# Performance work log

Measured on AMD Instinct MI355X. Metric: run time of the kernel, lower is better.

## Reference

```python
"""Hybrid bidirectional encoder block (Hymba-style parallel head groups).

Inputs:  x (BATCH, SEQ, D_MODEL) float32 plus learned parameters (per-layer tensors stacked on a leading DEPTH axis).
Output:  (BATCH, SEQ, D_MODEL).

Per layer (sandwich RMSNorm around every sub-layer):
  h += 1/2 * post(SwiGLU_1(pre(h)))                      macaron half-step FFN
  a  = pre(h); [q|k|v|u] = a @ W_in                       single combined input projection
  o_na = 2-D neighbourhood attention(q,k,v) + meta keys   8 heads x 64
  o_s5 = bidirectional S5 (32 groups x 16 ch, 64-dim complex state each) + GLU
  h += post([norm(o_na) | norm(o_s5)] @ W_out)
  h += 1/2 * post(SwiGLU_2(pre(h)))                      macaron half-step FFN
  h  = RMSNorm(h)                                         Conformer block-final norm
16 learned meta tokens are prepended before the first layer and dropped at the end.
"""
import math
import jax, jax.numpy as jnp
from jax import lax
import numpy as np

D_MODEL = 1024
BATCH = 8
SEQ = 2048
DEPTH = 1

N_META = 16
GRID_W = 64
NA_WIDTH = D_MODEL // 2
S5_WIDTH = D_MODEL - NA_WIDTH
MIX_WIDTH = NA_WIDTH + S5_WIDTH
NA_HEAD_DIM = 64
NA_HEADS = NA_WIDTH // NA_HEAD_DIM
NA_KH_MAX = 8
NA_KW = 16
S5_GROUP = 16
S5_GROUPS = S5_WIDTH // S5_GROUP
S5_STATE = 64
D_FF = ((8 * D_MODEL // 3 + 127) // 128) * 128
RMS_EPS = 1e-6
DT_MIN = 1e-3
DT_MAX = 1e-1
NEG_INF = -1e30


def rms_norm(x, g):
    xf = x.astype(jnp.float32)
    y = xf * lax.rsqrt(jnp.mean(xf * xf, axis=-1, keepdims=True) + RMS_EPS)
    return (y * g.astype(jnp.float32)).astype(x.dtype)


def swiglu(x, w_gate, w_up, w_down):
    return (jax.nn.silu(x @ w_gate) * (x @ w_up)) @ w_down


def _ssm_combine(e1, e2):
    a1, b1 = e1
    a2, b2 = e2
    return a1 * a2, a2 * b1 + b2


def s5_mixer(u, lam_re, lam_im, log_dt, b_re, b_im, c_re, c_im, d_skip, w_glu, b_glu):
    """u: (B, L, S5_WIDTH). Per direction arrays have leading axis 2 (0 = forward, 1 = backward)."""
    f32 = jnp.float32
    bsz, length, _ = u.shape
    uf = u.astype(f32).reshape(bsz, length, S5_GROUPS, S5_GROUP)
    uc = uf.astype(jnp.complex64)
    y = uf * d_skip.astype(f32).reshape(S5_GROUPS, S5_GROUP)
    for direction in range(2):
        lam = lax.complex(lam_re[direction].astype(f32), lam_im[direction].astype(f32))
        dt = jnp.exp(log_dt[direction].astype(f32))[:, None]
        lam_bar = jnp.exp(lam * dt)
        b = lax.complex(b_re[direction].astype(f32), b_im[direction].astype(f32))
        b_bar = ((lam_bar - 1.0) / lam)[..., None] * b
        bu = jnp.einsum('blgh,gph->blgp', uc, b_bar)
        a = jnp.broadcast_to(lam_bar, bu.shape)
        _, states = lax.associative_scan(_ssm_combine, (a, bu), axis=1, reverse=(direction == 1))
        y = y + jnp.einsum('blgp,ghp->blgh', jnp.real(states), c_re[direction].astype(f32)) \
              - jnp.einsum('blgp,ghp->blgh', jnp.imag(states), c_im[direction].astype(f32))
    y = jax.nn.gelu(y.reshape(bsz, length, S5_WIDTH))
    y = y * jax.nn.sigmoid(y @ w_glu.astype(f32) + b_glu.astype(f32))
    return y.astype(u.dtype)


def neighbourhood_attention(q, k, v, rpb):
    """q, k, v: (B, L, NA_HEADS, NA_HEAD_DIM) with L = N_META + n_tok; rpb: (NA_HEADS, 2*KH_MAX-1, 2*KW-1)."""
    f32 = jnp.float32
    bsz, length = q.shape[0], q.shape[1]
    n_tok = length - N_META
    rows = n_tok // GRID_W
    kh = min(NA_KH_MAX, rows)
    kw = NA_KW
    scale = NA_HEAD_DIM ** -0.5
    qm, qt = q[:, :N_META], q[:, N_META:]
    km, kt = k[:, :N_META], k[:, N_META:]
    vm, vt = v[:, :N_META], v[:, N_META:]

    r = np.arange(rows)
    row_start = np.clip(r - kh // 2, 0, rows - kh)
    row_idx = row_start[:, None] + np.arange(kh)[None, :]
    c = np.arange(GRID_W)
    col_start = np.clip(c - kw // 2, 0, GRID_W - kw)
    col_in = (c[None, :] >= col_start[:, None]) & (c[None, :] < col_start[:, None] + kw)
    dr = row_idx - r[:, None] + NA_KH_MAX - 1
    dc = np.clip(c[None, :] - c[:, None] + kw - 1, 0, 2 * kw - 2)
    bias = rpb.astype(f32)[:, dr[:, None, :, None], dc[None, :, None, :]]
    bias = jnp.where(jnp.asarray(col_in)[None, None, :, None, :], bias, NEG_INF)
    bias = bias.reshape(NA_HEADS, rows, GRID_W, kh * GRID_W)

    qg = qt.reshape(bsz, rows, GRID_W, NA_HEADS, NA_HEAD_DIM)
    kg = kt.reshape(bsz, rows, GRID_W, NA_HEADS, NA_HEAD_DIM)
    vg = vt.reshape(bsz, rows, GRID_W, NA_HEADS, NA_HEAD_DIM)
    kb = jnp.take(kg, row_idx, axis=1).reshape(bsz, rows, kh * GRID_W, NA_HEADS, NA_HEAD_DIM)
    vb = jnp.take(vg, row_idx, axis=1).reshape(bsz, rows, kh * GRID_W, NA_HEADS, NA_HEAD_DIM)

    s_loc = jnp.einsum('brqhd,brkhd->bhrqk', qg, kb, preferred_element_type=f32) * scale + bias
    s_meta = jnp.einsum('brqhd,bmhd->bhrqm', qg, km, preferred_element_type=f32) * scale
    p = jax.nn.softmax(jnp.concatenate([s_loc, s_meta], axis=-1), axis=-1)
    p_loc, p_meta = p[..., :kh * GRID_W], p[..., kh * GRID_W:]
    o_tok = jnp.einsum('bhrqk,brkhd->brqhd', p_loc.astype(v.dtype), vb) \
          + jnp.einsum('bhrqm,bmhd->brqhd', p_meta.astype(v.dtype), vm)
    o_tok = o_tok.reshape(bsz, n_tok, NA_HEADS, NA_HEAD_DIM)

    s_mm = jnp.einsum('bqhd,bmhd->bhqm', qm, km, preferred_element_type=f32) * scale
    o_meta = jnp.einsum('bhqm,bmhd->bqhd', jax.nn.softmax(s_mm, axis=-1).astype(v.dtype), vm)
    return jnp.concatenate([o_meta, o_tok], axis=1).reshape(bsz, length, NA_WIDTH)


def setup_inputs(seed: int = 0) -> dict:
    key = jax.random.key(seed)
    ks = iter(jax.random.split(key, 40))
    f32 = jnp.float32

    def nrm(shape, scale):
        return jax.random.normal(next(ks), shape, f32) * scale

    def gain(shape):
        return 1.0 + 0.02 * jax.random.normal(next(ks), shape, f32)

    L = DEPTH
    n_idx = jnp.arange(S5_STATE, dtype=f32)
    inp = {}
    inp['x'] = nrm((BATCH, SEQ, D_MODEL), 1.0)
    inp['meta_tokens'] = nrm((N_META, D_MODEL), 1.0)
    inp['ffn1_pre_g'] = gain((L, D_MODEL))
    inp['ffn1_post_g'] = gain((L, D_MODEL))
    inp['ffn1_w_gate'] = nrm((L, D_MODEL, D_FF), D_MODEL ** -0.5)
    inp['ffn1_w_up'] = nrm((L, D_MODEL, D_FF), D_MODEL ** -0.5)
    inp['ffn1_w_down'] = nrm((L, D_FF, D_MODEL), D_FF ** -0.5)
    inp['mix_pre_g'] = gain((L, D_MODEL))
    inp['w_in'] = nrm((L, D_MODEL, 3 * NA_WIDTH + S5_WIDTH), D_MODEL ** -0.5)
    inp['na_rpb'] = nrm((L, NA_HEADS, 2 * NA_KH_MAX - 1, 2 * NA_KW - 1), 0.05)
    inp['s5_lam_re'] = -0.5 + nrm((L, 2, S5_GROUPS, S5_STATE), 0.01)
    inp['s5_lam_im'] = math.pi * n_idx + nrm((L, 2, S5_GROUPS, S5_STATE), 0.01)
    inp['s5_log_dt'] = jax.random.uniform(next(ks), (L, 2, S5_GROUPS), f32, math.log(DT_MIN), math.log(DT_MAX))
    inp['s5_b_re'] = nrm((L, 2, S5_GROUPS, S5_STATE, S5_GROUP), (0.5 / S5_GROUP) ** 0.5)
    inp['s5_b_im'] = nrm((L, 2, S5_GROUPS, S5_STATE, S5_GROUP), (0.5 / S5_GROUP) ** 0.5)
    inp['s5_c_re'] = nrm((L, 2, S5_GROUPS, S5_GROUP, S5_STATE), (0.5 / S5_STATE) ** 0.5)
    inp['s5_c_im'] = nrm((L, 2, S5_GROUPS, S5_GROUP, S5_STATE), (0.5 / S5_STATE) ** 0.5)
    inp['s5_d'] = nrm((L, S5_WIDTH), 1.0)
    inp['s5_w_glu'] = nrm((L, S5_WIDTH, S5_WIDTH), S5_WIDTH ** -0.5)
    inp['s5_b_glu'] = nrm((L, S5_WIDTH), 0.02)
    inp['na_out_g'] = gain((L, NA_WIDTH))
    inp['s5_out_g'] = gain((L, S5_WIDTH))
    inp['w_out'] = nrm((L, MIX_WIDTH, D_MODEL), MIX_WIDTH ** -0.5)
    inp['mix_post_g'] = gain((L, D_MODEL))
    inp['ffn2_pre_g'] = gain((L, D_MODEL))
    inp['ffn2_post_g'] = gain((L, D_MODEL))
    inp['ffn2_w_gate'] = nrm((L, D_MODEL, D_FF), D_MODEL ** -0.5)
    inp['ffn2_w_up'] = nrm((L, D_MODEL, D_FF), D_MODEL ** -0.5)
    inp['ffn2_w_down'] = nrm((L, D_FF, D_MODEL), D_FF ** -0.5)
    inp['final_g'] = gain((L, D_MODEL))
    return inp


def reference(x, meta_tokens, ffn1_pre_g, ffn1_post_g, ffn1_w_gate, ffn1_w_up, ffn1_w_down,
              mix_pre_g, w_in, na_rpb, s5_lam_re, s5_lam_im, s5_log_dt, s5_b_re, s5_b_im,
              s5_c_re, s5_c_im, s5_d, s5_w_glu, s5_b_glu, na_out_g, s5_out_g, w_out, mix_post_g,
              ffn2_pre_g, ffn2_post_g, ffn2_w_gate, ffn2_w_up, ffn2_w_down, final_g):
    bsz = x.shape[0]
    meta = jnp.broadcast_to(meta_tokens.astype(x.dtype)[None], (bsz, N_META, D_MODEL))
    h = jnp.concatenate([meta, x], axis=1)
    length = h.shape[1]
    for i in range(DEPTH):
        f = swiglu(rms_norm(h, ffn1_pre_g[i]), ffn1_w_gate[i], ffn1_w_up[i], ffn1_w_down[i])
        h = h + 0.5 * rms_norm(f, ffn1_post_g[i])
        a = rms_norm(h, mix_pre_g[i])
        proj = a @ w_in[i]
        q = proj[..., :NA_WIDTH].reshape(bsz, length, NA_HEADS, NA_HEAD_DIM)
        k = proj[..., NA_WIDTH:2 * NA_WIDTH].reshape(bsz, length, NA_HEADS, NA_HEAD_DIM)
        v = proj[..., 2 * NA_WIDTH:3 * NA_WIDTH].reshape(bsz, length, NA_HEADS, NA_HEAD_DIM)
        u = proj[..., 3 * NA_WIDTH:]
        o_na = neighbourhood_attention(q, k, v, na_rpb[i])
        o_s5 = s5_mixer(u, s5_lam_re[i], s5_lam_im[i], s5_log_dt[i], s5_b_re[i], s5_b_im[i],
                        s5_c_re[i], s5_c_im[i], s5_d[i], s5_w_glu[i], s5_b_glu[i])
        mix = jnp.concatenate([rms_norm(o_na, na_out_g[i]), rms_norm(o_s5, s5_out_g[i])], axis=-1) @ w_out[i]
        h = h + rms_norm(mix, mix_post_g[i])
        f = swiglu(rms_norm(h, ffn2_pre_g[i]), ffn2_w_gate[i], ffn2_w_up[i], ffn2_w_down[i])
        h = h + 0.5 * rms_norm(f, ffn2_post_g[i])
        h = rms_norm(h, final_g[i])
    return h[:, N_META:]
```

## Files before the change

kernel.hip:

```cpp
#include <hip/hip_runtime.h>
#include <hip/hip_cooperative_groups.h>
#include <cstdio>
#include <cstdint>
namespace cg = cooperative_groups;
namespace pg8 {
#define PG8_LAS __attribute__((address_space(3)))
typedef unsigned short bf16_t;
typedef short bf16x8 __attribute__((ext_vector_type(8)));
typedef float f32x4 __attribute__((ext_vector_type(4)));
typedef unsigned u32x4 __attribute__((ext_vector_type(4)));
constexpr int BM = 256, BK = 64, HALF = 128, HTB = HALF * BK * 2  , STAGE_BYTES = 8 * HTB, NXCD = 8, WGM = 8;

__host__ __device__ __forceinline__ int lds_byte(int r, int c) { const int st = (r >> 4) * 2 + (c >> 5), rr = r & 15, cc = c & 31, ob = rr * 64 + cc * 2; return st * 1024 + (ob ^ (((ob >> 9) & 1) << 5)); }
__host__ __device__ __forceinline__ void stage_rc(int b, int& R, int& C) { const int st = b / 1024, sb = b % 1024, swz = sb ^ (((sb >> 9) & 1) << 5); R = (st >> 1) * 16 + swz / 64; C = (st & 1) * 32 + (swz % 64) / 2; }
__host__ __device__ __forceinline__ int perm32(int rho) { const int n = rho >> 4, i = rho & 15; return 8 * (i >> 2) + 4 * n + (i & 3); }

struct Unit { int pm, pn; };
struct Gemm { const bf16_t* A; const bf16_t* Bt; int M, N, K; };

struct StaticOrder {
    int nM, nN, nwg, G, c;
    __host__ __device__ void init(int M, int N, int G_, int c_) { nM = M / BM; nN = N / BM; nwg = nM * nN; G = G_; c = c_; }
    __host__ __device__ bool next(int i, Unit& u) const {
        const long L = (long)i * G + c; if (L >= nwg) return false;
        int wgid = (int)L; { const int q = nwg / NXCD, r = nwg % NXCD, xcd = wgid % NXCD, off = wgid / NXCD; wgid = (xcd < r ? xcd * (q + 1) : r * (q + 1) + (xcd - r) * q) + off; }
        const int nig = WGM * nN, gid = wgid / nig, fm = gid * WGM, gsz = (nM - fm) < WGM ? (nM - fm) : WGM;
        u.pm = fm + ((wgid % nig) % gsz); u.pn = (wgid % nig) / gsz; return true;
    }
    __device__ __forceinline__ void a_ready(const Unit&) const {}
    __device__ __forceinline__ void done(const Unit&) const {}
};

__device__ __forceinline__ unsigned cvt_pk_bf16(float lo, float hi) { unsigned r; asm volatile("v_cvt_pk_bf16_f32 %0, %1, %2" : "=v"(r) : "v"(lo), "v"(hi)); return r; }
typedef float f32x2 __attribute__((ext_vector_type(2)));
__device__ __forceinline__ f32x2 gelu_pk(f32x2 v) {
    const f32x2 av = __builtin_elementwise_abs(v), d = av * 0.2316418882f + 1.0f;
    f32x2 t; t.x = __builtin_amdgcn_rcpf(d.x); t.y = __builtin_amdgcn_rcpf(d.y);
    f32x2 q = t * 0.5307027145f + (-0.7265760135f); q = q * t + 0.7107068705f; q = q * t + (-0.142248368f); q = q * t + 0.127414796f; q = q * t;
    const f32x2 s = (v * v) * (-0.72134752044f);
    f32x2 e; e.x = __builtin_amdgcn_exp2f(s.x); e.y = __builtin_amdgcn_exp2f(s.y);
    const f32x2 m = v * (q * e), r = v - m;
    f32x2 o; o.x = v.x < 0.f ? m.x : r.x; o.y = v.y < 0.f ? m.y : r.y; return o;
}

template <int ACT  > struct EpiBf16 {
    static constexpr bool PERM = true, AFTER_DRAIN = false; static_assert(ACT == 0 || ACT == 1, "EpiBf16: ACT is 0 (none) or 1 (gelu_pk)");
    bf16_t* O; int ldc; const float* bias; int split_cols; size_t split_stride; float scale0;
    __device__ __forceinline__ void operator()(const f32x4 (&acc)[2][2][4][2], const Unit& u, int wr, int wc, int fr, int fq) const {
        const int row0 = u.pm * BM + wr * 64 + fr; int colt = u.pn * BM; bf16_t* base = O;
        float sc = 1.f; if (split_cols) { const int t = colt / split_cols; base += (size_t)t * split_stride; colt -= t * split_cols; if (t == 0) sc = scale0; }
        const int col0 = colt + wc * 32 + 8 * fq, bcol0 = u.pn * BM + wc * 32 + 8 * fq;
        f32x4 bv[2][2];
#pragma unroll
        for (int bj = 0; bj < 2; ++bj)
#pragma unroll
            for (int n = 0; n < 2; ++n) bv[bj][n] = bias ? *(const f32x4*)(bias + bcol0 + bj * HALF + 4 * n) : (f32x4){0.f, 0.f, 0.f, 0.f};
#pragma unroll
        for (int ai = 0; ai < 2; ++ai)
#pragma unroll
            for (int m = 0; m < 4; ++m) { bf16_t* rowp = base + (size_t)(row0 + ai * HALF + m * 16) * ldc + col0;
#pragma unroll
                for (int bj = 0; bj < 2; ++bj) { f32x4 v0 = acc[ai][bj][m][0] + bv[bj][0], v1 = acc[ai][bj][m][1] + bv[bj][1];
                    if (ACT == 1) { f32x2 a = gelu_pk((f32x2){v0[0], v0[1]}), b = gelu_pk((f32x2){v0[2], v0[3]}), c = gelu_pk((f32x2){v1[0], v1[1]}), d = gelu_pk((f32x2){v1[2], v1[3]});
                        v0 = (f32x4){a.x, a.y, b.x, b.y}; v1 = (f32x4){c.x, c.y, d.x, d.y}; }
                    v0 = v0 * sc; v1 = v1 * sc; u32x4 w; w.x = cvt_pk_bf16(v0[0], v0[1]); w.y = cvt_pk_bf16(v0[2], v0[3]); w.z = cvt_pk_bf16(v1[0], v1[1]); w.w = cvt_pk_bf16(v1[2], v1[3]);
                    *(u32x4*)(rowp + bj * HALF) = w; } }
    }
};
__device__ __forceinline__ float fast_sigmoid(float x) { return __builtin_amdgcn_rcpf(1.0f + __builtin_amdgcn_exp2f(-1.44269504089f * x)); }
struct EpiSwiGLU {
    static constexpr bool PERM = true, AFTER_DRAIN = false;
    bf16_t* O; int ldc;
    __device__ __forceinline__ void operator()(const f32x4 (&acc)[2][2][4][2], const Unit& u, int wr, int wc, int fr, int fq) const {
        const int row0 = u.pm * BM + wr * 64 + fr; const int col0 = u.pn * HALF + wc * 32 + 8 * fq;
#pragma unroll
        for (int ai = 0; ai < 2; ++ai)
#pragma unroll
            for (int m = 0; m < 4; ++m) { bf16_t* rowp = O + (size_t)(row0 + ai * HALF + m * 16) * ldc + col0;
                f32x4 g0 = acc[ai][0][m][0], g1 = acc[ai][0][m][1], u0 = acc[ai][1][m][0], u1 = acc[ai][1][m][1];
                f32x4 v0, v1;
#pragma unroll
                for (int e = 0; e < 4; ++e) { v0[e] = g0[e] * fast_sigmoid(g0[e]) * u0[e]; v1[e] = g1[e] * fast_sigmoid(g1[e]) * u1[e]; }
                u32x4 w; w.x = cvt_pk_bf16(v0[0], v0[1]); w.y = cvt_pk_bf16(v0[2], v0[3]); w.z = cvt_pk_bf16(v1[0], v1[1]); w.w = cvt_pk_bf16(v1[2], v1[3]);
                *(u32x4*)rowp = w; }
    }
};
struct EpiF32 {
    static constexpr bool PERM = false, AFTER_DRAIN = false;
    float* O; int ldc;
    __device__ __forceinline__ void operator()(const f32x4 (&acc)[2][2][4][2], const Unit& u, int wr, int wc, int fr, int fq) const {
        const int row0 = u.pm * BM + wr * 64 + fr; const int col0 = u.pn * BM + wc * 32 + 4 * fq;
#pragma unroll
        for (int ai = 0; ai < 2; ++ai)
#pragma unroll
            for (int m = 0; m < 4; ++m) { float* rowp = O + (size_t)(row0 + ai * HALF + m * 16) * ldc + col0;
#pragma unroll
                for (int bj = 0; bj < 2; ++bj)
#pragma unroll
                    for (int n = 0; n < 2; ++n) *(f32x4*)(rowp + bj * HALF + n * 16) = acc[ai][bj][m][n]; }
    }
};
struct EpiGLU {
    static constexpr bool PERM = true, AFTER_DRAIN = false;
    const bf16_t* Y; int ldy; const float* bias; bf16_t* O; int ldc;
    __device__ __forceinline__ void operator()(const f32x4 (&acc)[2][2][4][2], const Unit& u, int wr, int wc, int fr, int fq) const {
        const int row0 = u.pm * BM + wr * 64 + fr; const int col0 = u.pn * BM + wc * 32 + 8 * fq;
#pragma unroll
        for (int ai = 0; ai < 2; ++ai)
#pragma unroll
            for (int m = 0; m < 4; ++m) { const size_t row = (size_t)(row0 + ai * HALF + m * 16);
#pragma unroll
                for (int bj = 0; bj < 2; ++bj) { const int c = col0 + bj * HALF;
                    const u32x4 yv = *(const u32x4*)(Y + row * ldy + c);
                    const f32x4 b0 = *(const f32x4*)(bias + c), b1 = *(const f32x4*)(bias + c + 4);
                    const f32x4 z0 = acc[ai][bj][m][0] + b0, z1 = acc[ai][bj][m][1] + b1;
                    float y[8]; y[0] = __uint_as_float(yv.x << 16); y[1] = __uint_as_float(yv.x & 0xffff0000u); y[2] = __uint_as_float(yv.y << 16); y[3] = __uint_as_float(yv.y & 0xffff0000u);
                    y[4] = __uint_as_float(yv.z << 16); y[5] = __uint_as_float(yv.z & 0xffff0000u); y[6] = __uint_as_float(yv.w << 16); y[7] = __uint_as_float(yv.w & 0xffff0000u);
                    u32x4 w; w.x = cvt_pk_bf16(y[0] * fast_sigmoid(z0[0]), y[1] * fast_sigmoid(z0[1])); w.y = cvt_pk_bf16(y[2] * fast_sigmoid(z0[2]), y[3] * fast_sigmoid(z0[3]));
                    w.z = cvt_pk_bf16(y[4] * fast_sigmoid(z1[0]), y[5] * fast_sigmoid(z1[1])); w.w = cvt_pk_bf16(y[6] * fast_sigmoid(z1[2]), y[7] * fast_sigmoid(z1[3]));
                    *(u32x4*)(O + row * ldc + c) = w; } }
    }
};
template <class Epi, class Sched, bool ALIGN_EPI = false, bool SP2 = false>
__device__ __forceinline__ void gemm_phase(PG8_LAS unsigned char* lds, const Gemm g, const Sched& S, const Epi& E) {
    const int tid = threadIdx.x, wid = __builtin_amdgcn_readfirstlane(tid >> 6), lane = tid & 63, wr = wid >> 2, wc = wid & 3, fr = lane & 15, fq = lane >> 4;
    const int K = g.K, nt = K / BK;
    unsigned voffA[2], voffB[2];
#pragma unroll
    for (int i = 0; i < 2; ++i) { int R, C; stage_rc(tid * 16 + i * 8192, R, C); const int Rb = Epi::PERM ? ((R & ~31) + perm32(R & 31)) : R;
        voffA[i] = (unsigned)(R * K + C) * 2u; voffB[i] = (unsigned)(Rb * K + C) * 2u; }
    const size_t kstep = (size_t)(BK * 2);
    const size_t hstep = (size_t)HALF * K * 2;
    const size_t tstep = 2 * hstep;
    const unsigned ldsw = (unsigned)wid * 1024u;
    const int aoff = lds_byte(wr * 64 + fr, fq * 8), boff = lds_byte(wc * 32 + fr, fq * 8);
#define PG8_SA(b, h) (((b) * 2 + (h)) * HTB)
#define PG8_SB(b, h) ((4 + (b) * 2 + (h)) * HTB)
#define PG8_STAGE(bufoff, gbase, voff) do { _Pragma("unroll") for (int _i = 0; _i < 2; ++_i) \
        __builtin_amdgcn_global_load_lds((const unsigned*)((const char*)(gbase) + (voff)[_i]), (PG8_LAS unsigned*)(lds + (bufoff) + ldsw + _i * 8192), 16, 0, 0); } while (0)
#define PG8_LDA(dst, b, h) do { _Pragma("unroll") for (int m = 0; m < 4; ++m) _Pragma("unroll") for (int k = 0; k < 2; ++k) dst[m][k] = *(const PG8_LAS bf16x8*)(lds + PG8_SA(b, h) + aoff + m * 2048 + k * 1024); } while (0)
#define PG8_LDB(dst, b, h) do { _Pragma("unroll") for (int n = 0; n < 2; ++n) _Pragma("unroll") for (int k = 0; k < 2; ++k) dst[n][k] = *(const PG8_LAS bf16x8*)(lds + PG8_SB(b, h) + boff + n * 2048 + k * 1024); } while (0)
#define PG8_MMA(ai, bj, At, Bt) do { __builtin_amdgcn_s_setprio(1); _Pragma("unroll") for (int m = 0; m < 4; ++m) _Pragma("unroll") for (int n = 0; n < 2; ++n) _Pragma("unroll") for (int k = 0; k < 2; ++k) \
        acc[ai][bj][m][n] = __builtin_amdgcn_mfma_f32_16x16x32_bf16(Bt[n][k], At[m][k], acc[ai][bj][m][n], 0, 0, 0); __builtin_amdgcn_s_setprio(0); } while (0)
#define PG8_WAIT_V(n) asm volatile("s_waitcnt vmcnt(" #n ")" ::: "memory")
#define PG8_WAIT_L(n) asm volatile("s_waitcnt lgkmcnt(" #n ")" ::: "memory")
#define PG8_BAR __builtin_amdgcn_s_barrier()
#define PG8_SCHED __builtin_amdgcn_sched_barrier(0)
    Unit cur, nxt; int ui = 0;
    if (!S.next(0, cur)) return;
    f32x4 acc[2][2][4][2];
#pragma unroll
    for (int a = 0; a < 2; ++a)
#pragma unroll
        for (int b = 0; b < 2; ++b)
#pragma unroll
            for (int m = 0; m < 4; ++m)
#pragma unroll
// ... 188 lines not shown
        const int m = ch >> 6, k0 = (ch & 63) * 8; const int t = m >> 4, h = m & 15; float v[8];
        if (k0 < 256) { const int j = k0 >> 4, hb = k0 & 15;
#pragma unroll
            for (int e = 0; e < 8; ++e) { const int hp = hb + e; float x;
                if (j < t) x = KT[((0 * 16 + (t - j)) * 16 + h) * 16 + hp]; else if (j > t) x = KT[((1 * 16 + (j - t)) * 16 + h) * 16 + hp];
                else { x = KT[((0 * 16 + 0) * 16 + h) * 16 + hp] + KT[((1 * 16 + 0) * 16 + h) * 16 + hp]; if (hp == h) x += dsk[g * 16 + h]; }
                v[e] = x; }
        } else { const int kk = k0 - 256; const int dir = kk >> 7, ri = (kk >> 6) & 1, pb = kk & 63; const int ex = dir == 0 ? t + 1 : 16 - t;
#pragma unroll
            for (int e = 0; e < 8; ++e) { const int p = pb + e; const float c_r = Cr[(dir * 16 + h) * 64 + p], c_i = Ci[(dir * 16 + h) * 64 + p], w_r = PWr[(dir * 17 + ex) * 64 + p], w_i = PWi[(dir * 17 + ex) * 64 + p];
                v[e] = ri == 0 ? (c_r * w_r - c_i * w_i) : -(c_r * w_i + c_i * w_r); }
        }
        v4u o; o.x = pk2(v[0], v[1]); o.y = pk2(v[2], v[3]); o.z = pk2(v[4], v[5]); o.w = pk2(v[6], v[7]);
        *(v4u*)(WY + (size_t)m * 512 + k0) = o;
    }
    for (int ch = tid; ch < 256 * 32; ch += 512) {
        const int m = ch >> 5, k0 = (ch & 31) * 8; const int dir = m >> 7, ri = (m >> 6) & 1, p = m & 63; const int j = k0 >> 4, hb = k0 & 15; const int ex = dir == 0 ? 15 - j : j;
        const float w_r = PWr[(dir * 17 + ex) * 64 + p], w_i = PWi[(dir * 17 + ex) * 64 + p]; float v[8];
#pragma unroll
        for (int e = 0; e < 8; ++e) { const float b_r = BBr[(dir * 64 + p) * 16 + hb + e], b_i = BBi[(dir * 64 + p) * 16 + hb + e]; v[e] = ri == 0 ? (w_r * b_r - w_i * b_i) : (w_r * b_i + w_i * b_r); }
        v4u o; o.x = pk2(v[0], v[1]); o.y = pk2(v[2], v[3]); o.z = pk2(v[4], v[5]); o.w = pk2(v[6], v[7]);
        *(v4u*)(WSg + (size_t)m * 256 + k0) = o;
    }
    __syncthreads();
}

template <int NT>
__device__ __forceinline__ void skinny16(const bf16* __restrict__ A, int K, const bf16* __restrict__ B0, const bf16* __restrict__ B1, f32x4& c0, f32x4& c1, int lane) {
    const int fr = lane & 15, fq = lane >> 4;
    const bf16* ap = A + (size_t)fr * K + 8 * fq; const bf16* bp0 = B0 + (size_t)fr * K + 8 * fq; const bf16* bp1 = B1 + (size_t)fr * K + 8 * fq;
    c0 = (f32x4){0.f, 0.f, 0.f, 0.f}; c1 = c0;
#pragma unroll 8
    for (int s = 0; s < K / 32; ++s) { const bf16x8 av = *(const bf16x8*)(ap + 32 * s); const bf16x8 b0 = *(const bf16x8*)(bp0 + 32 * s);
        c0 = MFMA16(av, b0, c0);
        if (NT == 2) { const bf16x8 b1 = *(const bf16x8*)(bp1 + 32 * s); c1 = MFMA16(av, b1, c1); } }
}

__device__ __forceinline__ bf16x8 pack8(f32x4 lo, f32x4 hi) { v4u w; w.x = pk2(lo.x, lo.y); w.y = pk2(lo.z, lo.w); w.z = pk2(hi.x, hi.y); w.w = pk2(hi.z, hi.w); return __builtin_bit_cast(bf16x8, w); }
__device__ __forceinline__ void na_job(int jid, int lane, const bf16* __restrict__ Q, const bf16* __restrict__ Kb, const bf16* __restrict__ Vt, const bf16* __restrict__ Km, const bf16* __restrict__ Vtm,
                                       const float* __restrict__ rpb, bf16* __restrict__ Ona) {
    const int j = jid & 3, r = (jid >> 2) & 31, h = (jid >> 7) & 7, b = jid >> 10;
    const int fr = lane & 15, fq = lane >> 4;
    const int rs = min(max(r - 4, 0), 24), c0 = min(max(16 * j - 8, 0), 32), cq = 16 * j + fr, cs = min(max(cq - 8, 0), 48);
    const size_t qtok = (size_t)b * SEQ + r * 64 + cq;
    const bf16x8 qf0 = *(const bf16x8*)(Q + qtok * 512 + h * 64 + 8 * fq), qf1 = *(const bf16x8*)(Q + qtok * 512 + h * 64 + 32 + 8 * fq);
    f32x4 sc[8][2], scm;
    const f32x4 z4 = (f32x4){0.f, 0.f, 0.f, 0.f};
#pragma unroll
    for (int kr = 0; kr < 8; ++kr)
#pragma unroll
        for (int t = 0; t < 2; ++t) { const int kc = c0 + 8 * (fr >> 2) + 4 * t + (fr & 3); const size_t tok = (size_t)b * SEQ + (rs + kr) * 64 + kc;
            const bf16x8 k0 = *(const bf16x8*)(Kb + tok * 512 + h * 64 + 8 * fq), k1 = *(const bf16x8*)(Kb + tok * 512 + h * 64 + 32 + 8 * fq);
            f32x4 acc = MFMA16(k0, qf0, z4); sc[kr][t] = MFMA16(k1, qf1, acc); }
    { const bf16x8 k0 = *(const bf16x8*)(Km + fr * 512 + h * 64 + 8 * fq), k1 = *(const bf16x8*)(Km + fr * 512 + h * 64 + 32 + 8 * fq);
      f32x4 acc = MFMA16(k0, qf0, z4); scm = MFMA16(k1, qf1, acc); }
    float mx = -3.0e38f;
    const float* rp = rpb + h * 15 * 31;
#pragma unroll
    for (int kr = 0; kr < 8; ++kr) { const int dr = rs + kr - r + 7;
#pragma unroll
        for (int t = 0; t < 2; ++t)
#pragma unroll
            for (int i = 0; i < 4; ++i) { const int kc = c0 + 8 * fq + 4 * t + i; const bool valid = (kc >= cs) && (kc < cs + 16); const int dc = min(max(kc - cq + 15, 0), 30);
                const float s = valid ? sc[kr][t][i] * 0.125f + rp[dr * 31 + dc] : -1.0e30f; sc[kr][t][i] = s; mx = fmaxf(mx, s); } }
#pragma unroll
    for (int i = 0; i < 4; ++i) { scm[i] *= 0.125f; mx = fmaxf(mx, scm[i]); }
    mx = fmaxf(mx, __shfl_xor(mx, 16)); mx = fmaxf(mx, __shfl_xor(mx, 32));
    float sum = 0.f;
#pragma unroll
    for (int kr = 0; kr < 8; ++kr)
#pragma unroll
        for (int t = 0; t < 2; ++t)
#pragma unroll
            for (int i = 0; i < 4; ++i) { const float p = __expf(sc[kr][t][i] - mx); sc[kr][t][i] = p; sum += p; }
#pragma unroll
    for (int i = 0; i < 4; ++i) { const float p = __expf(scm[i] - mx); scm[i] = p; sum += p; }
    sum += __shfl_xor(sum, 16); sum += __shfl_xor(sum, 32);
    const float inv = 1.0f / sum;
    f32x4 o[4] = {z4, z4, z4, z4};
#pragma unroll
    for (int kr = 0; kr < 8; ++kr) { const bf16x8 pb = pack8(sc[kr][0], sc[kr][1]);
        const size_t tok0 = (size_t)b * SEQ + (rs + kr) * 64 + c0 + 8 * fq;
#pragma unroll
        for (int dt = 0; dt < 4; ++dt) { const bf16x8 vf = *(const bf16x8*)(Vt + (size_t)(h * 64 + 16 * dt + fr) * MT + tok0); o[dt] = MFMA16(vf, pb, o[dt]); } }
    { const bf16x8 pb = pack8(scm, z4);
#pragma unroll
      for (int dt = 0; dt < 4; ++dt) { const v2u lo = *(const v2u*)(Vtm + (h * 64 + 16 * dt + fr) * 16 + 4 * fq); v4u w; w.x = lo.x; w.y = lo.y; w.z = 0u; w.w = 0u;
          o[dt] = MFMA16(__builtin_bit_cast(bf16x8, w), pb, o[dt]); } }
#pragma unroll
    for (int dt = 0; dt < 4; ++dt) { const f32x4 v = o[dt] * inv; v2u w; w.x = pk2(v.x, v.y); w.y = pk2(v.z, v.w);
        *(v2u*)(Ona + qtok * 1024 + h * 64 + 16 * dt + 4 * fq) = w; }
}

__device__ __forceinline__ void s5b_job(int jid, int lane, const bf16* __restrict__ U, const bf16* __restrict__ Um, const bf16* __restrict__ WS, float* __restrict__ S) {
    const bool meta = jid >= 2048; const int g = meta ? jid - 2048 : (jid >> 6), nt = jid & 63;
    const int fr = lane & 15, fq = lane >> 4; const int cc = nt * 16 + fr;
    const bf16* ub = meta ? Um + (fq >> 1) * 512 + 16 * g + 8 * (fq & 1) : U + ((size_t)cc * 16 + (fq >> 1)) * 512 + 16 * g + 8 * (fq & 1);
    bf16x8 uf[8];
#pragma unroll
    for (int s = 0; s < 8; ++s) uf[s] = *(const bf16x8*)(ub + (2 * s) * 512);
    const bf16* wp = WS + (size_t)g * 65536 + fr * 256 + 8 * fq;
    const int b = cc >> 7, c = (cc & 127) + 1;
    float* sp = meta ? S + ((size_t)(fr * NCH) * NG + g) * 256 + 4 * fq : S + ((size_t)(b * NCH + c) * NG + g) * 256 + 4 * fq;
    const bool wr = !meta || fr < NB;
#pragma unroll 2
    for (int mt = 0; mt < 16; ++mt) { f32x4 acc = (f32x4){0.f, 0.f, 0.f, 0.f};
#pragma unroll
        for (int s = 0; s < 8; ++s) { const bf16x8 af = *(const bf16x8*)(wp + mt * 4096 + 32 * s); acc = MFMA16(af, uf[s], acc); }
        if (wr) *(f32x4*)(sp + 16 * mt) = acc; }
}
__device__ __forceinline__ void s5c_job(int wid, int lane, const Args& a, const float* __restrict__ S, bf16* __restrict__ XX) {
    const int dir = wid & 1, g = (wid >> 1) & 31, b = wid >> 6, p = lane; const int gi = dir * NG + g;
    const float dt = expf(a.in[I_LOGDT][gi]); const float lr = a.in[I_LRE][gi * 64 + p], li = a.in[I_LIM][gi * 64 + p];
    const float mag = expf(16.0f * lr * dt); float sn, cs; sincosf(16.0f * li * dt, &sn, &cs); const float ar = mag * cs, ai = mag * sn;
    float xr = 0.f, xi = 0.f;
#pragma unroll 8
    for (int st = 0; st < NCH; ++st) { const int c = dir == 0 ? st : NCH - 1 - st; const size_t idx = ((size_t)(b * NCH + c) * NG + g) * 256 + dir * 128 + p;
        XX[idx] = (bf16)f2bf(xr); XX[idx + 64] = (bf16)f2bf(xi);
        const float sr = S[idx], si = S[idx + 64]; const float nr = ar * xr - ai * xi + sr, ni = ar * xi + ai * xr + si; xr = nr; xi = ni; }
}
__device__ __forceinline__ float gelu_tanh(float x) { const float z = 0.7978845608028654f * (x + 0.044715f * x * x * x); const float e = __expf(2.0f * z); const float th = 1.0f - 2.0f / (e + 1.0f); return 0.5f * x * (1.0f + th); }
__device__ __forceinline__ void s5d_job(int jid, int lane, const bf16* __restrict__ U, const bf16* __restrict__ XX, const bf16* __restrict__ WY, bf16* __restrict__ Yg) {
    const int g = jid >> 6, nt = jid & 63; const int fr = lane & 15, fq = lane >> 4; const int cc = nt * 16 + fr; const int b = cc >> 7, c = (cc & 127) + 1;
    const bf16* ub = U + ((size_t)cc * 16 + (fq >> 1)) * 512 + 16 * g + 8 * (fq & 1);
    const bf16* xp = XX + ((size_t)(b * NCH + c) * NG + g) * 256 + 8 * fq;
    bf16x8 uf[8], xf[8];
#pragma unroll
    for (int s = 0; s < 8; ++s) { uf[s] = *(const bf16x8*)(ub + (2 * s) * 512); xf[s] = *(const bf16x8*)(xp + 32 * s); }
    const bf16* wp = WY + (size_t)g * 131072 + fr * 512 + 8 * fq;
#pragma unroll 2
    for (int mt = 0; mt < 16; ++mt) { f32x4 acc = (f32x4){0.f, 0.f, 0.f, 0.f};
#pragma unroll
        for (int s = 0; s < 8; ++s) { const bf16x8 af = *(const bf16x8*)(wp + mt * 8192 + 32 * s); acc = MFMA16(af, uf[s], acc); }
#pragma unroll
        for (int s = 0; s < 8; ++s) { const bf16x8 af = *(const bf16x8*)(wp + mt * 8192 + 256 + 32 * s); acc = MFMA16(af, xf[s], acc); }
        v2u w; w.x = pk2(gelu_tanh(acc.x), gelu_tanh(acc.y)); w.y = pk2(gelu_tanh(acc.z), gelu_tanh(acc.w));
        *(v2u*)(Yg + ((size_t)cc * 16 + mt) * 512 + 16 * g + 4 * fq) = w; }
}
__device__ __forceinline__ void mix_row(bf16* row, const float* __restrict__ gna, const float* __restrict__ gs5, int lane) {
    v4u x0 = ((const v4u*)row)[lane], x1 = ((const v4u*)row)[64 + lane];
    float a[8], c[8];
    a[0] = bflo(x0.x); a[1] = bfhi(x0.x); a[2] = bflo(x0.y); a[3] = bfhi(x0.y); a[4] = bflo(x0.z); a[5] = bfhi(x0.z); a[6] = bflo(x0.w); a[7] = bfhi(x0.w);
    c[0] = bflo(x1.x); c[1] = bfhi(x1.x); c[2] = bflo(x1.y); c[3] = bfhi(x1.y); c[4] = bflo(x1.z); c[5] = bfhi(x1.z); c[6] = bflo(x1.w); c[7] = bfhi(x1.w);
    float s0 = 0.f, s1 = 0.f;
#pragma unroll
    for (int e = 0; e < 8; ++e) { s0 += a[e] * a[e]; s1 += c[e] * c[e]; }
    const float r0 = 1.0f / sqrtf(wave_sum(s0) * (1.0f / 512.0f) + RMS_EPS), r1 = 1.0f / sqrtf(wave_sum(s1) * (1.0f / 512.0f) + RMS_EPS);
    const f32x4 g00 = ((const f32x4*)gna)[2 * lane], g01 = ((const f32x4*)gna)[2 * lane + 1], g10 = ((const f32x4*)gs5)[2 * lane], g11 = ((const f32x4*)gs5)[2 * lane + 1];
    v4u o0, o1;
    o0.x = pk2(a[0] * r0 * g00.x, a[1] * r0 * g00.y); o0.y = pk2(a[2] * r0 * g00.z, a[3] * r0 * g00.w); o0.z = pk2(a[4] * r0 * g01.x, a[5] * r0 * g01.y); o0.w = pk2(a[6] * r0 * g01.z, a[7] * r0 * g01.w);
    o1.x = pk2(c[0] * r1 * g10.x, c[1] * r1 * g10.y); o1.y = pk2(c[2] * r1 * g10.z, c[3] * r1 * g10.w); o1.z = pk2(c[4] * r1 * g11.x, c[5] * r1 * g11.y); o1.w = pk2(c[6] * r1 * g11.z, c[7] * r1 * g11.w);
    ((v4u*)row)[lane] = o0; ((v4u*)row)[64 + lane] = o1;
}
__global__ void __launch_bounds__(NWAVES * 64, 2) hyb_fwd(Args args) {
    extern __shared__ __attribute__((aligned(16))) unsigned char lds_raw[];
    cg::grid_group grid = cg::this_grid();
    LAS unsigned char* lds = (LAS unsigned char*)lds_raw;
    const int tid = threadIdx.x, lane = tid & 63, wave = __builtin_amdgcn_readfirstlane(tid >> 6);
    const int G = gridDim.x, bx = blockIdx.x;
    const int gw = bx * NWAVES + wave, NGW = G * NWAVES;
    const int sw = wave * G + bx;
    unsigned char* ws = args.ws;
    bf16* A1M = (bf16*)(ws + WS_META + OM_A1); bf16* ACTM = (bf16*)(ws + WS_META + OM_ACT); float* FM = (float*)(ws + WS_META + OM_F); bf16* A2M = (bf16*)(ws + WS_META + OM_A2);
    bf16* KM = (bf16*)(ws + WS_META + OM_K); bf16* UM = (bf16*)(ws + WS_META + OM_U); bf16* VTM = (bf16*)(ws + WS_META + OM_VT);
    bf16* WGU1 = (bf16*)(ws + WS_WGU1); bf16* WD1 = (bf16*)(ws + WS_WD1); bf16* WQKU = (bf16*)(ws + WS_WQKU); bf16* WV = (bf16*)(ws + WS_WV); bf16* WGLU = (bf16*)(ws + WS_WGLU);
    bf16* WOUT = (bf16*)(ws + WS_WOUT); bf16* WGU2 = (bf16*)(ws + WS_WGU2); bf16* WD2 = (bf16*)(ws + WS_WD2); bf16* WSS = (bf16*)(ws + WS_WS); bf16* WY = (bf16*)(ws + WS_WY);
    bf16* AB = (bf16*)(ws + WS_A); float* HB = (float*)(ws + WS_H); bf16* ACT = (bf16*)(ws + WS_ACT);
    bf16* QB = (bf16*)(ws + WS_Q); bf16* KB = (bf16*)(ws + WS_K); bf16* VT = (bf16*)(ws + WS_VT); bf16* UB = (bf16*)(ws + WS_U); bf16* YG = (bf16*)(ws + WS_YG);
    float* FO = args.out;
    float* SS = (float*)((unsigned char*)args.out + OUT_S); bf16* XX = (bf16*)((unsigned char*)args.out + OUT_XX);
    const float* X = args.in[I_X];
#define GSYNC() grid.sync()

    if (bx < NG) s5_prep_group(args, bx, (LAS float*)lds, tid);
    {
        LAS float* scr = (LAS float*)(lds + wave * 16384);
        constexpr int IT_FF = 1408, IT_IN = 1024, IT_GLU = 128, IT_OUT = 512;
        constexpr int NITEMS = 6 * IT_FF + IT_IN + IT_GLU + IT_OUT;
        for (int it = gw; it < NITEMS; it += NGW) {
            int r = it;
            if (r < 2 * IT_FF) { const bool up = r >= IT_FF; if (up) r -= IT_FF; const int kb = r / 88, nb = r % 88, n0 = nb * 32;
                tr_item(args.in[up ? I_F1WU : I_F1WG], 1024, DFF, kb * 64, n0, WGU1 + (size_t)(256 * (n0 >> 7) + (n0 & 127) + (up ? 128 : 0)) * 1024, scr, lane); continue; } r -= 2 * IT_FF;
            if (r < IT_FF) { const int kb = r / 32, nb = r % 32; tr_item(args.in[I_F1WD], DFF, 1024, kb * 64, nb * 32, WD1 + (size_t)(nb * 32) * DFF, scr, lane); continue; } r -= IT_FF;
            if (r < IT_IN) { const int kb = r / 64, nb = r % 64, n0 = nb * 32;
                bf16* dst = n0 < 1024 ? WQKU + (size_t)n0 * 1024 : (n0 < 1536 ? WV + (size_t)(n0 - 1024) * 1024 : WQKU + (size_t)(n0 - 512) * 1024);
                tr_item(args.in[I_WIN], 1024, 2048, kb * 64, n0, dst, scr, lane); continue; } r -= IT_IN;
            if (r < IT_GLU) { const int kb = r / 16, nb = r % 16; tr_item(args.in[I_WGLU], 512, 512, kb * 64, nb * 32, WGLU + (size_t)(nb * 32) * 512, scr, lane); continue; } r -= IT_GLU;
            if (r < IT_OUT) { const int kb = r / 32, nb = r % 32; tr_item(args.in[I_WOUT], 1024, 1024, kb * 64, nb * 32, WOUT + (size_t)(nb * 32) * 1024, scr, lane); continue; } r -= IT_OUT;
            if (r < 2 * IT_FF) { const bool up = r >= IT_FF; if (up) r -= IT_FF; const int kb = r / 88, nb = r % 88, n0 = nb * 32;
                tr_item(args.in[up ? I_F2WU : I_F2WG], 1024, DFF, kb * 64, n0, WGU2 + (size_t)(256 * (n0 >> 7) + (n0 & 127) + (up ? 128 : 0)) * 1024, scr, lane); continue; } r -= 2 * IT_FF;
            { const int kb = r / 32, nb = r % 32; tr_item(args.in[I_F2WD], DFF, 1024, kb * 64, nb * 32, WD2 + (size_t)(nb * 32) * DFF, scr, lane); }
        }
        for (int m = gw; m < MT + 16; m += NGW) {
            if (m < MT) row_norm_bf16(X + (size_t)m * DM, args.in[I_F1PRE], AB + (size_t)m * DM, lane);
            else row_norm_bf16(args.in[I_META] + (size_t)(m - MT) * DM, args.in[I_F1PRE], A1M + (size_t)(m - MT) * DM, lane);
        }
    }
    GSYNC();

    if (sw < 176) { const int pn = sw >> 3, qq = sw & 7; f32x4 c0, c1;
        skinny16<2>(A1M, 1024, WGU1 + (size_t)(256 * pn + 16 * qq) * 1024, WGU1 + (size_t)(256 * pn + 128 + 16 * qq) * 1024, c0, c1, lane);
        const int fr = lane & 15, fq = lane >> 4;
#pragma unroll
        for (int i = 0; i < 4; ++i) ACTM[(4 * fq + i) * DFF + 128 * pn + 16 * qq + fr] = (bf16)f2bf(c0[i] * pg8::fast_sigmoid(c0[i]) * c1[i]); }
    { pg8::Gemm g{AB, WGU1, MT, 2 * DFF, 1024}; pg8::StaticOrder S; S.init(MT, 2 * DFF, G, bx); pg8::EpiSwiGLU E{ACT, DFF};
      pg8::gemm_phase<pg8::EpiSwiGLU, pg8::StaticOrder, true, true>(lds, g, S, E); }
    GSYNC();

    if (sw < 64) { f32x4 c0, c1; skinny16<1>(ACTM, DFF, WD1 + (size_t)(16 * sw) * DFF, WD1, c0, c1, lane); const int fr = lane & 15, fq = lane >> 4;
#pragma unroll
        for (int i = 0; i < 4; ++i) FM[(4 * fq + i) * 1024 + 16 * sw + fr] = c0[i]; }
    { pg8::Gemm g{ACT, WD1, MT, 1024, DFF}; pg8::StaticOrder S; S.init(MT, 1024, G, bx); pg8::EpiF32 E{FO, 1024};
      pg8::gemm_phase<pg8::EpiF32, pg8::StaticOrder, true, true>(lds, g, S, E); }
    GSYNC();

    for (int m = gw; m < MT + 16; m += NGW) {
        if (m < MT) row_res_norm(X + (size_t)m * DM, FO + (size_t)m * DM, args.in[I_F1POST], 0.5f, HB + (size_t)m * DM, args.in[I_MIXPRE], AB + (size_t)m * DM, nullptr, lane);
        else { const int q = m - MT; row_res_norm(args.in[I_META] + (size_t)q * DM, FM + (size_t)q * DM, args.in[I_F1POST], 0.5f, nullptr, args.in[I_MIXPRE], A2M + (size_t)q * DM, nullptr, lane); }
    }
    GSYNC();

    if (sw < 96) { f32x4 c0, c1; const int fr = lane & 15, fq = lane >> 4;
        if (sw < 64) { skinny16<1>(A2M, 1024, WQKU + (size_t)(512 + 16 * sw) * 1024, WQKU, c0, c1, lane);
            bf16* dst = sw < 32 ? KM + 16 * sw : UM + 16 * (sw - 32);
#pragma unroll
            for (int i = 0; i < 4; ++i) dst[(4 * fq + i) * 512 + fr] = (bf16)f2bf(c0[i]); }
        else { const int q = sw - 64; skinny16<1>(A2M, 1024, WV + (size_t)(16 * q) * 1024, WV, c0, c1, lane);
            v2u w; w.x = pk2(c0[0], c0[1]); w.y = pk2(c0[2], c0[3]); *(v2u*)(VTM + (16 * q + fr) * 16 + 4 * fq) = w; } }
    { pg8::Gemm g{AB, WQKU, MT, 1536, 1024}; pg8::StaticOrder S; S.init(MT, 1536, G, bx); pg8::EpiBf16<0> E{QB, 512, nullptr, 512, (size_t)MT * 512, 1.f};
      pg8::gemm_phase<pg8::EpiBf16<0>, pg8::StaticOrder, true, true>(lds, g, S, E); }
    { const bool trick = (G == 256);
      if (!trick || bx >= 128) { pg8::Gemm g{WV, AB, 512, MT, 1024}; pg8::StaticOrder S; S.init(512, MT, G, trick ? bx - 128 : bx); pg8::EpiBf16<0> E{VT, MT, nullptr, 0, 0, 1.f};
          pg8::gemm_phase<pg8::EpiBf16<0>, pg8::StaticOrder, true, true>(lds, g, S, E); } }
    GSYNC();

    for (int j = gw; j < 2080; j += NGW) s5b_job(j, lane, UB, UM, WSS, SS);
    for (int j = gw; j < 8192; j += NGW) na_job(j, lane, QB, KB, VT, KM, VTM, args.in[I_RPB], AB);
    GSYNC();

    for (int j = sw; j < 512; j += NGW) s5c_job(j, lane, args, SS, XX);
    GSYNC();

    for (int j = gw; j < 2048; j += NGW) s5d_job(j, lane, UB, XX, WY, YG);
    GSYNC();

    { pg8::Gemm g{YG, WGLU, MT, 512, 512}; pg8::StaticOrder S; S.init(MT, 512, G, bx); pg8::EpiGLU E{YG, 512, args.in[I_BGLU], AB + 512, 1024};
      pg8::gemm_phase<pg8::EpiGLU, pg8::StaticOrder, true, true>(lds, g, S, E); }
    GSYNC();

    for (int m = gw; m < MT; m += NGW) mix_row(AB + (size_t)m * DM, args.in[I_NAG], args.in[I_S5G], lane);
    GSYNC();

    { pg8::Gemm g{AB, WOUT, MT, 1024, 1024}; pg8::StaticOrder S; S.init(MT, 1024, G, bx); pg8::EpiF32 E{FO, 1024};
      pg8::gemm_phase<pg8::EpiF32, pg8::StaticOrder, true, true>(lds, g, S, E); }
    GSYNC();

    for (int m = gw; m < MT; m += NGW) row_res_norm(HB + (size_t)m * DM, FO + (size_t)m * DM, args.in[I_MIXPOST], 1.0f, HB + (size_t)m * DM, args.in[I_F2PRE], AB + (size_t)m * DM, nullptr, lane);
    GSYNC();

    { pg8::Gemm g{AB, WGU2, MT, 2 * DFF, 1024}; pg8::StaticOrder S; S.init(MT, 2 * DFF, G, bx); pg8::EpiSwiGLU E{ACT, DFF};
      pg8::gemm_phase<pg8::EpiSwiGLU, pg8::StaticOrder, true, true>(lds, g, S, E); }
    GSYNC();

    { pg8::Gemm g{ACT, WD2, MT, 1024, DFF}; pg8::StaticOrder S; S.init(MT, 1024, G, bx); pg8::EpiF32 E{FO, 1024};
      pg8::gemm_phase<pg8::EpiF32, pg8::StaticOrder, true, true>(lds, g, S, E); }
    GSYNC();

    for (int m = gw; m < MT; m += NGW) row_res_norm(HB + (size_t)m * DM, FO + (size_t)m * DM, args.in[I_F2POST], 0.5f, nullptr, args.in[I_FINAL], nullptr, FO + (size_t)m * DM, lane);
}

extern "C" void kernel_launch(void* const* d_in, const int* in_sizes, int n_in, void* d_out, int out_size, void* d_ws, size_t ws_size, hipStream_t stream) {
    static int grid_blocks = 0;
    if (grid_blocks == 0) {
        if (n_in != N_IN || out_size != MT * DM || ws_size < WS_END) { fprintf(stderr, "kernel_launch: unexpected problem (n_in %d out %d ws %zu)\n", n_in, out_size, ws_size); grid_blocks = -1; return; }
        int dev = 0, cus = 0, per_cu = 0;
        (void)hipGetDevice(&dev); (void)hipDeviceGetAttribute(&cus, hipDeviceAttributeMultiprocessorCount, dev);
        (void)hipFuncSetAttribute((const void*)hyb_fwd, hipFuncAttributeMaxDynamicSharedMemorySize, LDS_BYTES);
        (void)hipOccupancyMaxActiveBlocksPerMultiprocessor(&per_cu, (const void*)hyb_fwd, NWAVES * 64, LDS_BYTES);
        if (per_cu < 1) { fprintf(stderr, "kernel_launch: occupancy query reports %d blocks per CU\n", per_cu); per_cu = 1; }
        (void)hipGetLastError();
        grid_blocks = cus;
    }
    if (grid_blocks < 0) return;
    Args a{};
    for (int i = 0; i < N_IN; ++i) a.in[i] = (const float*)d_in[i];
    a.out = (float*)d_out; a.ws = (unsigned char*)d_ws;
    void* kargs[] = {&a};
    hipError_t e = hipLaunchCooperativeKernel((const void*)hyb_fwd, dim3(grid_blocks), dim3(NWAVES * 64), kargs, LDS_BYTES, stream);
    if (e != hipSuccess) fprintf(stderr, "cooperative launch failed: %s (grid %d)\n", hipGetErrorString(e), grid_blocks);
}
```

Before: 1.456 ms.

## Replace cooperative grid.sync with hierarchical per-XCD atomic barrier

Swaps the cooperative-groups grid barrier for a custom two-level barrier: blocks first arrive on a per-XCD counter, then one leader per XCD arrives on a top-level counter, with generation counters and sleep-based spinning. A memset of the barrier words in the workspace is added before each launch. The aim is to cut grid-wide synchronisation latency across the many phase boundaries. Probe macros for repeating phases are added but default to zero. Risks include correctness if the barrier words overlap live workspace data, the extra memset launch, and the timeout escape that silently breaks the barrier.

```diff
diff --git a/kernel.hip b/kernel.hip
--- a/kernel.hip
+++ b/kernel.hip
@@ -3,6 +3,11 @@
 #include <cstdio>
 #include <cstdint>
 namespace cg = cooperative_groups;
+#define PROBE_NA 0
+#define PROBE_S5B 0
+#define PROBE_S5C 0
+#define PROBE_S5D 0
+#define PROBE_SYNC 0
 namespace pg8 {
 #define PG8_LAS __attribute__((address_space(3)))
 typedef unsigned short bf16_t;
@@ -497,6 +502,73 @@
     o1.x = pk2(c[0] * r1 * g10.x, c[1] * r1 * g10.y); o1.y = pk2(c[2] * r1 * g10.z, c[3] * r1 * g10.w); o1.z = pk2(c[4] * r1 * g11.x, c[5] * r1 * g11.y); o1.w = pk2(c[6] * r1 * g11.z, c[7] * r1 * g11.w);
     ((v4u*)row)[lane] = o0; ((v4u*)row)[64 + lane] = o1;
 }
+#define XB_TMO      128
+#define XB_XCNT(j)  (256  + 64 * (j))
+#define XB_XSUB(j)  (1280 + 64 * (j))
+#define XB_XGEN(j)  (2304 + 64 * (j))
+#define XB_TOP      3328
+#define XB_TOPGEN   3392
+#define XCD_BAR_WORDS 3456
+#define XB_SPIN_CAP (1u << 18)
+
+__device__ __forceinline__ unsigned xb_ld(unsigned* p)              { return __hip_atomic_load(p, __ATOMIC_RELAXED, __HIP_MEMORY_SCOPE_AGENT); }
+__device__ __forceinline__ unsigned xb_add(unsigned* p, unsigned v) { return __hip_atomic_fetch_add(p, v, __ATOMIC_RELAXED, __HIP_MEMORY_SCOPE_AGENT); }
+__device__ __forceinline__ unsigned xb_xcc_id() { return (unsigned)__builtin_amdgcn_s_getreg((3 << 11) | 20) & 0xFu; }
+#define XB_SPIN(cond, bar) do { unsigned _sp = 0; while (cond) { __builtin_amdgcn_s_sleep(1); \
+    if ((++_sp & 255u) == 0u) { if (xb_ld(&(bar)[XB_TMO])) break; if (_sp > XB_SPIN_CAP) { atomicAdd(&(bar)[XB_TMO], 1u); break; } } } } while (0)
+
+struct XcdBarrier {
+    unsigned* bar; unsigned x;
+    volatile LAS unsigned* st;
+};
+
+__device__ __forceinline__ XcdBarrier xcd_barrier_post(unsigned* bar, volatile LAS unsigned* st) {
+    XcdBarrier b; b.bar = bar; b.x = xb_xcc_id(); b.st = st;
+    if (threadIdx.x == 0) (void)xb_add(&bar[XB_XCNT(b.x)], 1u);
+    return b;
+}
+__device__ __forceinline__ void xcd_barrier_complete(unsigned* bar, unsigned x, unsigned& nloc, unsigned& nx) {
+    const unsigned G = gridDim.x * gridDim.y * gridDim.z;
+    unsigned sum, cnt, mine, sp = 0u;
+    for (;;) {
+        sum = 0u; cnt = 0u; mine = 0u;
+#pragma unroll
+        for (unsigned j = 0; j < 16; ++j) { const unsigned c = xb_ld(&bar[XB_XCNT(j)]); sum += c; cnt += (c > 0u) ? 1u : 0u; mine = (j == x) ? c : mine; }
+        if (sum == G) break;
+        __builtin_amdgcn_s_sleep(1);
+        if ((++sp & 255u) == 0u) { if (xb_ld(&bar[XB_TMO])) break; if (sp > XB_SPIN_CAP) { atomicAdd(&bar[XB_TMO], 1u); break; } }
+    }
+    nloc = mine > 0u ? mine : 1u; nx = cnt > 0u ? cnt : 1u;
+}
+
+__device__ __forceinline__ void xcd_barrier(const XcdBarrier& b) {
+    asm volatile("s_waitcnt vmcnt(0)" ::: "memory");
+    __syncthreads();
+    if (threadIdx.x == 0) {
+        unsigned* bar = b.bar;
+        __builtin_amdgcn_s_waitcnt(0);
+        unsigned nloc = b.st[0], nx = b.st[1];
+        if (nloc == 0u) { xcd_barrier_complete(bar, b.x, nloc, nx); b.st[0] = nloc; b.st[1] = nx; }
+        const unsigned old = xb_add(&bar[XB_XSUB(b.x)], 1u);
+        const unsigned gen = old / nloc;
+        if (old + 1u == (gen + 1u) * nloc) {
+            __builtin_amdgcn_fence(__ATOMIC_RELEASE, "agent");
+            asm volatile("s_waitcnt vmcnt(0)" ::: "memory");
+            const unsigned og = xb_add(&bar[XB_TOP], 1u);
+            const unsigned tg = og / nx;
+            if (og + 1u == (tg + 1u) * nx) xb_add(&bar[XB_TOPGEN], 1u);
+            else XB_SPIN(xb_ld(&bar[XB_TOPGEN]) == tg, bar);
+            __builtin_amdgcn_fence(__ATOMIC_ACQUIRE, "agent");
+            xb_add(&bar[XB_XGEN(b.x)], 1u);
+            asm volatile("s_waitcnt vmcnt(0)" ::: "memory");
+        } else {
+            XB_SPIN(xb_ld(&bar[XB_XGEN(b.x)]) == gen, bar);
+            __builtin_amdgcn_fence(__ATOMIC_ACQUIRE, "agent");
+            asm volatile("s_waitcnt vmcnt(0)" ::: "memory");
+        }
+    }
+    __syncthreads();
+}
 __global__ void __launch_bounds__(NWAVES * 64, 2) hyb_fwd(Args args) {
     extern __shared__ __attribute__((aligned(16))) unsigned char lds_raw[];
     cg::grid_group grid = cg::this_grid();
@@ -515,7 +587,11 @@
     float* FO = args.out;
     float* SS = (float*)((unsigned char*)args.out + OUT_S); bf16* XX = (bf16*)((unsigned char*)args.out + OUT_XX);
     const float* X = args.in[I_X];
-#define GSYNC() grid.sync()
+    if (tid < 2) ((volatile LAS unsigned*)(lds + 131072))[tid] = 0u;
+    __syncthreads();
+    const XcdBarrier xbar = xcd_barrier_post((unsigned*)ws, (volatile LAS unsigned*)(lds + 131072));
+    if (args.ws == nullptr) grid.sync();
+#define GSYNC() do { for (int rep_ = 0; rep_ < 1 + PROBE_SYNC; ++rep_) xcd_barrier(xbar); } while (0)
 
     if (bx < NG) s5_prep_group(args, bx, (LAS float*)lds, tid);
     {
@@ -579,13 +655,17 @@
           pg8::gemm_phase<pg8::EpiBf16<0>, pg8::StaticOrder, true, true>(lds, g, S, E); } }
     GSYNC();
 
+    for (int rep = 0; rep < 1 + PROBE_S5B; ++rep)
     for (int j = gw; j < 2080; j += NGW) s5b_job(j, lane, UB, UM, WSS, SS);
+    for (int rep = 0; rep < 1 + PROBE_NA; ++rep)
     for (int j = gw; j < 8192; j += NGW) na_job(j, lane, QB, KB, VT, KM, VTM, args.in[I_RPB], AB);
     GSYNC();
 
+    for (int rep = 0; rep < 1 + PROBE_S5C; ++rep)
     for (int j = sw; j < 512; j += NGW) s5c_job(j, lane, args, SS, XX);
     GSYNC();
 
+    for (int rep = 0; rep < 1 + PROBE_S5D; ++rep)
     for (int j = gw; j < 2048; j += NGW) s5d_job(j, lane, UB, XX, WY, YG);
     GSYNC();
 
@@ -627,6 +707,7 @@
         grid_blocks = cus;
     }
     if (grid_blocks < 0) return;
+    if (hipMemsetAsync(d_ws, 0, 16384, stream) != hipSuccess) { fprintf(stderr, "kernel_launch: memset failed\n"); return; }
     Args a{};
     for (int i = 0; i < N_IN; ++i) a.in[i] = (const float*)d_in[i];
     a.out = (float*)d_out; a.ws = (unsigned char*)d_ws;
```

After: 1.248 ms. 14.3% less time.
